# Performance work log

Hardware: AMD Instinct MI355X
Metric: run time of the kernel (lower is better)

The kernel has to match this reference:

```python
import jax, jax.numpy as jnp
from jax import lax
import numpy as np

D_MODEL = 2048
BATCH = 4
SEQ = 4096
DEPTH = 1

MLSTM_HEADS = 4
MLSTM_DK = 256
MLSTM_DV = 256
MLSTM_CONV = 4
MLSTM_CHUNK = 64
RWKV_HEADS = 16
RWKV_HEAD = 64
RWKV_WIDTH = RWKV_HEADS * RWKV_HEAD
W_LORA = 96
A_LORA = 96
G_LORA = 256
PEER_HEADS = 8
N_KEYS = 128
N_EXPERTS = N_KEYS * N_KEYS
PEER_TOPK = 16
D_KEY = 256
EXPERT_BLOCK = 128
RMS_EPS = 1e-6
GN_EPS = 64e-5
L2_EPS = 1e-12

MLSTM_QK = MLSTM_HEADS * MLSTM_DK
MLSTM_V = MLSTM_HEADS * MLSTM_DV
MLSTM_COLS = 2 * MLSTM_QK + 2 * MLSTM_V + 2 * MLSTM_HEADS
RWKV_COLS = 3 * RWKV_WIDTH + W_LORA + A_LORA + G_LORA
GATE_COLS = 2 * D_MODEL
D_IN = MLSTM_COLS + RWKV_COLS + GATE_COLS


def rms_norm(x, gain):
    xf = x.astype(jnp.float32)
    y = xf * lax.rsqrt(jnp.mean(xf * xf, axis=-1, keepdims=True) + RMS_EPS)
    return (y * gain.astype(jnp.float32)).astype(x.dtype)


def split_columns(p, sizes):
    offsets = np.cumsum(np.array(sizes))[:-1].tolist()
    return jnp.split(p, offsets, axis=-1)


def token_shift(p):
    return jnp.pad(p, ((0, 0), (1, 0), (0, 0)))[:, :-1]


def causal_depthwise_conv(p, w):
    K, C = w.shape
    return lax.conv_general_dilated(
        p, w[:, None, :].astype(p.dtype), window_strides=(1,), padding=[(K - 1, 0)],
        dimension_numbers=('NWC', 'WIO', 'NWC'), feature_group_count=C)


def mlstm_chunkwise(q, k, v, ig, lf):
    B, H, T, DK = q.shape
    DV = v.shape[-1]
    L = MLSTM_CHUNK
    NC = T // L
    q = q * DK ** -0.5
    causal = jnp.tril(jnp.ones((L, L), dtype=bool))

    def chunks(t):
        return jnp.moveaxis(t.reshape(B, H, NC, L, *t.shape[3:]), 2, 0)

    def step(carry, xs):
        C, n, m = carry
        qc, kc, vc, igc, lfc = xs
        b = jnp.cumsum(lfc, axis=-1)
        dmat = b[..., :, None] - b[..., None, :] + igc[..., None, :]
        dmat = jnp.where(causal, dmat, -jnp.inf)
        inter = b + m[..., None]
        m_t = jnp.maximum(inter, jnp.max(dmat, axis=-1))
        s = jnp.einsum('bhtd,bhsd->bhts', qc, kc) * jnp.exp(dmat - m_t[..., None])
        w_inter = jnp.exp(inter - m_t)
        num = (jnp.einsum('bhts,bhsv->bhtv', s, vc)
               + w_inter[..., None] * jnp.einsum('bhtd,bhdv->bhtv', qc, C))
        den = jnp.sum(s, axis=-1) + w_inter * jnp.einsum('bhtd,bhd->bht', qc, n)
        h = num / jnp.maximum(jnp.abs(den), jnp.exp(-m_t))[..., None]
        g_end = b[..., -1:] - b + igc
        m_new = jnp.maximum(b[..., -1] + m, jnp.max(g_end, axis=-1))
        decay = jnp.exp(b[..., -1] + m - m_new)
        ws = jnp.exp(g_end - m_new[..., None])
        C_new = decay[..., None, None] * C + jnp.einsum('bhsd,bhsv->bhdv', kc * ws[..., None], vc)
        n_new = decay[..., None] * n + jnp.einsum('bhsd,bhs->bhd', kc, ws)
        return (C_new, n_new, m_new), h

    init = (jnp.zeros((B, H, DK, DV), jnp.float32),
            jnp.zeros((B, H, DK), jnp.float32),
            jnp.zeros((B, H), jnp.float32))
    _, h = lax.scan(step, init, tuple(chunks(t) for t in (q, k, v, ig, lf)))
    return jnp.moveaxis(h, 0, 2).reshape(B, H, T, DV)


def mlstm_branch(p, conv_w, b_i, b_f):
    B, T, _ = p.shape
    qk, v, o, i_pre, f_pre = split_columns(p, (2 * MLSTM_QK, MLSTM_V, MLSTM_V, MLSTM_HEADS, MLSTM_HEADS))
    qk = jax.nn.silu(causal_depthwise_conv(qk, conv_w))
    q, k = jnp.split(qk, 2, axis=-1)

    def heads(t):
        return t.reshape(B, T, MLSTM_HEADS, -1).transpose(0, 2, 1, 3).astype(jnp.float32)

    ig = (i_pre + b_i).astype(jnp.float32).transpose(0, 2, 1)
    lf = jax.nn.log_sigmoid((f_pre + b_f).astype(jnp.float32)).transpose(0, 2, 1)
    h = mlstm_chunkwise(heads(q), heads(k), heads(v), ig, lf)
    h = h.transpose(0, 2, 1, 3).reshape(B, T, MLSTM_V).astype(p.dtype)
    return jax.nn.sigmoid(o) * h


def wkv7_scan(r, decay, k, v, aa, bb):
    B, T, H, N = r.shape
    xs = tuple(jnp.moveaxis(t, 1, 0) for t in (r, decay, k, v, aa, bb))

    def step(S, inp):
        r_t, w_t, k_t, v_t, a_t, b_t = inp
        sa = jnp.einsum('bhvk,bhk->bhv', S, a_t)
        S = (S * w_t[:, :, None, :] + sa[..., None] * b_t[:, :, None, :]
             + v_t[..., None] * k_t[:, :, None, :])
        return S, jnp.einsum('bhvk,bhk->bhv', S, r_t)

    _, y = lax.scan(step, jnp.zeros((B, H, N, N), jnp.float32), xs)
    return jnp.moveaxis(y, 0, 1)


def rwkv7_branch(p, mu, w0, w2, a0, a2, g2, k_k, k_a, r_k, ln_w, ln_b):
    B, T, _ = p.shape
    p = p + (token_shift(p) - p) * mu
    r, k, v, wl, al, gl = split_columns(p, (RWKV_WIDTH, RWKV_WIDTH, RWKV_WIDTH, W_LORA, A_LORA, G_LORA))
    w = -jax.nn.softplus(-(w0 + jnp.tanh(wl) @ w2).astype(jnp.float32)) - 0.5
    decay = jnp.exp(-jnp.exp(w))
    a = jax.nn.sigmoid((a0 + al @ a2).astype(jnp.float32))
    g = jax.nn.sigmoid(gl) @ g2

    def heads(t):
        return t.astype(jnp.float32).reshape(B, T, RWKV_HEADS, RWKV_HEAD)

    kk = heads(k * k_k)
    kk = kk / jnp.maximum(jnp.sqrt(jnp.sum(kk * kk, axis=-1, keepdims=True)), L2_EPS)
    k = k.astype(jnp.float32) * (1.0 + (a - 1.0) * k_a)
    rh, kh, vh = heads(r), heads(k), heads(v)
    y = wkv7_scan(rh, heads(decay), kh, vh, -kk, kk * heads(a))
    mean = jnp.mean(y, axis=-1, keepdims=True)
    var = jnp.mean(jnp.square(y - mean), axis=-1, keepdims=True)
    y = ((y - mean) * lax.rsqrt(var + GN_EPS)).reshape(B, T, RWKV_WIDTH)
    y = y * ln_w.astype(jnp.float32) + ln_b.astype(jnp.float32)
    bonus = jnp.sum(rh * kh * r_k.astype(jnp.float32), axis=-1, keepdims=True) * vh
    y = y + bonus.reshape(B, T, RWKV_WIDTH)
    return y.astype(p.dtype) * g


def peer_ffn(xn, w_query, sub_keys, expert_u, expert_v):
    B, T, D = xn.shape
    NT = B * T
    xt = xn.reshape(NT, D)
    q = (xt @ w_query).reshape(NT, PEER_HEADS, 2, D_KEY // 2).astype(jnp.float32)
    s = jnp.einsum('nhpd,pkd->nhpk', q, sub_keys.astype(jnp.float32))
    v1, i1 = lax.top_k(s[:, :, 0], PEER_TOPK)
    v2, i2 = lax.top_k(s[:, :, 1], PEER_TOPK)
    cand = (v1[..., :, None] + v2[..., None, :]).reshape(NT, PEER_HEADS, PEER_TOPK * PEER_TOPK)
    best, ci = lax.top_k(cand, PEER_TOPK)
    e1 = jnp.take_along_axis(i1, ci // PEER_TOPK, axis=-1)
    e2 = jnp.take_along_axis(i2, ci % PEER_TOPK, axis=-1)
    idx = e1 * N_KEYS + e2
    gate = jax.nn.softmax(best, axis=-1)
    NB = NT // EXPERT_BLOCK
    HK = PEER_HEADS * PEER_TOPK
    xb = xt.reshape(NB, EXPERT_BLOCK, D)
    ib = idx.reshape(NB, EXPERT_BLOCK, HK)
    gb = gate.reshape(NB, EXPERT_BLOCK, HK)

    def block(args):
        xc, ic, gc = args
        act = jax.nn.gelu(jnp.einsum('cd,ced->ce', xc, expert_u[ic]), approximate=False)
        return jnp.einsum('ce,ced->cd', (gc * act).astype(xc.dtype), expert_v[ic])

    return lax.map(block, (xb, ib, gb)).reshape(B, T, D)


def setup_inputs(seed: int = 0) -> dict:
    key = jax.random.key(seed)
    ks = jax.random.split(key, 32)
    L = DEPTH

    def nrm(k, shape, scale):
        return jax.random.normal(k, shape, jnp.float32) * scale

    return {
        "x": nrm(ks[0], (BATCH, SEQ, D_MODEL), 1.0),
        "norm_mix_gain": 1.0 + nrm(ks[1], (L, D_MODEL), 0.05),
        "w_in": nrm(ks[2], (L, D_MODEL, D_IN), D_MODEL ** -0.5),
        "mlstm_conv": nrm(ks[3], (L, MLSTM_CONV, 2 * MLSTM_QK), MLSTM_CONV ** -0.5),
        "mlstm_b_i": nrm(ks[4], (L, MLSTM_HEADS), 0.1),
        "mlstm_b_f": jnp.linspace(3.0, 6.0, MLSTM_HEADS, dtype=jnp.float32)[None] + nrm(ks[5], (L, MLSTM_HEADS), 0.1),
        "rwkv_mu": jax.random.uniform(ks[6], (L, RWKV_COLS), jnp.float32),
        "rwkv_w0": nrm(ks[7], (L, RWKV_WIDTH), 0.5),
        "rwkv_w2": nrm(ks[8], (L, W_LORA, RWKV_WIDTH), W_LORA ** -0.5),
        "rwkv_a0": nrm(ks[9], (L, RWKV_WIDTH), 0.1),
        "rwkv_a2": nrm(ks[10], (L, A_LORA, RWKV_WIDTH), A_LORA ** -0.5),
        "rwkv_g2": nrm(ks[11], (L, G_LORA, RWKV_WIDTH), G_LORA ** -0.5),
        "rwkv_k_k": 0.85 + nrm(ks[12], (L, RWKV_WIDTH), 0.1),
        "rwkv_k_a": 1.0 + nrm(ks[13], (L, RWKV_WIDTH), 0.1),
        "rwkv_r_k": nrm(ks[14], (L, RWKV_HEADS, RWKV_HEAD), 0.1),
        "rwkv_ln_w": 1.0 + nrm(ks[15], (L, RWKV_WIDTH), 0.05),
        "rwkv_ln_b": nrm(ks[16], (L, RWKV_WIDTH), 0.01),
        "proj_mlstm": nrm(ks[17], (L, MLSTM_V, D_MODEL), MLSTM_V ** -0.5),
        "proj_rwkv": nrm(ks[18], (L, RWKV_WIDTH, D_MODEL), RWKV_WIDTH ** -0.5),
        "w_out": nrm(ks[19], (L, D_MODEL, D_MODEL), D_MODEL ** -0.5),
        "norm_ffn_gain": 1.0 + nrm(ks[20], (L, D_MODEL), 0.05),
        "peer_w_query": nrm(ks[21], (L, D_MODEL, PEER_HEADS * D_KEY), D_MODEL ** -0.5),
        "peer_sub_keys": nrm(ks[22], (L, 2, N_KEYS, D_KEY // 2), (D_KEY // 2) ** -0.5),
        "peer_u": nrm(ks[23], (L, N_EXPERTS, D_MODEL), D_MODEL ** -0.5),
        "peer_v": nrm(ks[24], (L, N_EXPERTS, D_MODEL), 0.5 * PEER_HEADS ** -0.5),
        "norm_final_gain": 1.0 + nrm(ks[25], (D_MODEL,), 0.05),
    }


def reference(x, norm_mix_gain, w_in, mlstm_conv, mlstm_b_i, mlstm_b_f, rwkv_mu, rwkv_w0, rwkv_w2,
              rwkv_a0, rwkv_a2, rwkv_g2, rwkv_k_k, rwkv_k_a, rwkv_r_k, rwkv_ln_w, rwkv_ln_b,
              proj_mlstm, proj_rwkv, w_out, norm_ffn_gain, peer_w_query, peer_sub_keys,
              peer_u, peer_v, norm_final_gain):
    h = x
    for l in range(DEPTH):
        xn = rms_norm(h, norm_mix_gain[l])
        p = xn @ w_in[l]
        p_m, p_r, p_g = split_columns(p, (MLSTM_COLS, RWKV_COLS, GATE_COLS))
        y_m = mlstm_branch(p_m, mlstm_conv[l], mlstm_b_i[l], mlstm_b_f[l])
        y_r = rwkv7_branch(p_r, rwkv_mu[l], rwkv_w0[l], rwkv_w2[l], rwkv_a0[l], rwkv_a2[l],
                           rwkv_g2[l], rwkv_k_k[l], rwkv_k_a[l], rwkv_r_k[l], rwkv_ln_w[l], rwkv_ln_b[l])
        g_m, g_r = jnp.split(jax.nn.sigmoid(p_g), 2, axis=-1)
        mixed = g_m * (y_m @ proj_mlstm[l]) + g_r * (y_r @ proj_rwkv[l])
        h = h + mixed @ w_out[l]
        h = h + peer_ffn(rms_norm(h, norm_ffn_gain[l]), peer_w_query[l], peer_sub_keys[l],
                         peer_u[l], peer_v[l])
    return rms_norm(h, norm_final_gain)
```

## Files before the change

kernel.hip:

```cpp
#include <hip/hip_runtime.h>
#include <hip/hip_cooperative_groups.h>
#include <cstdio>
namespace cg = cooperative_groups;

#define LAS __attribute__((address_space(3)))
typedef unsigned short bf16_t;
typedef short bf16x8 __attribute__((ext_vector_type(8)));
typedef float f32x4 __attribute__((ext_vector_type(4)));
typedef unsigned u32x4 __attribute__((ext_vector_type(4)));
typedef unsigned u32x2 __attribute__((ext_vector_type(2)));

constexpr int NT = 16384, SEQ = 4096, DM = 2048;
constexpr int LDPM = 4096, LDPR = 3584, LDPG = 4096, N1 = 11776;
constexpr size_t MiB = 1024ull * 1024ull;
constexpr size_t OFF_PM = 0, OFF_PR = 128 * MiB, OFF_PG = 240 * MiB, OFF_XN = 368 * MiB, OFF_WINT = 432 * MiB, OFF_WTS = 478 * MiB;
constexpr size_t OFF_PMT = OFF_WTS, OFF_PRT = OFF_WTS + 4 * MiB, OFF_WOT = OFF_WTS + 8 * MiB, OFF_WQT = OFF_WTS + 16 * MiB, OFF_WAT = OFF_WTS + 24 * MiB,
                 OFF_G2T = OFF_WTS + 25 * MiB, OFF_SUBK = OFF_WTS + 25 * MiB + 512 * 1024, WS_NEED = OFF_WTS + 26 * MiB;
constexpr size_t OFF_QC = OFF_XN, OFF_KC = OFF_XN + 32 * MiB, OFF_YR = OFF_WINT, OFF_Q = OFF_XN, OFF_XN2 = OFF_PR, OFF_PU = OFF_PM, OFF_PV = OFF_PM + 2048, OFF_SUBBAR = OFF_SUBK + 192 * 1024, OFF_XBAR = OFF_SUBBAR + 256,
                 OFF_SCU = OFF_SUBK + 64 * 1024, OFF_SCV = OFF_SCU + 64 * 1024;
constexpr size_t DO_WLOG = 0, DO_AG = 32 * MiB, DO_GG = 64 * MiB, DO_ALORA = 96 * MiB, DO_GB = 112 * MiB, DO_GA = DO_GB + 256 * 1024, DO_GW = DO_GA + 256 * 1024;
constexpr int LDS_BYTES = 150528;
#define XCD_BAR_WORDS 3456

struct KP {
// ... 473 lines not shown
        *(u32x2*)(YR + (size_t)tok * 1024 + ch) = ov;
    }
}

typedef short v4i16_t __attribute__((ext_vector_type(4)));
__device__ __forceinline__ bf16x8 tr_frag(const LAS unsigned char* base, int stride_b, int krow0, int ncol0, int lane) {
    const int g = lane >> 4, q = (lane & 15) >> 2, pp = lane & 3;
    const LAS unsigned char* a0 = base + (krow0 + 8 * g + q) * stride_b + (ncol0 + 4 * pp) * 2;
    const v4i16_t x = __builtin_amdgcn_ds_read_tr16_b64_v4i16((LAS v4i16_t*)a0), y = __builtin_amdgcn_ds_read_tr16_b64_v4i16((LAS v4i16_t*)(a0 + 4 * stride_b));
    return (bf16x8){x[0], x[1], x[2], x[3], y[0], y[1], y[2], y[3]};
}
__device__ void mlstm_run(const KP& p, int item, LAS unsigned char* lds) {
    const int tid0 = tid_l();
    const int bh = item >> 3, b = bh >> 2, h = bh & 3, dv0 = (item & 7) * 32;
    const size_t tokbase = (size_t)b * SEQ;
    LAS bf16_t* Qs = (LAS bf16_t*)(lds + 0);
    LAS bf16_t* Ks = (LAS bf16_t*)(lds + 33792);
    LAS bf16_t* Vs = (LAS bf16_t*)(lds + 67584);
    LAS bf16_t* Vws = (LAS bf16_t*)(lds + 74752);
    LAS bf16_t* Ss = (LAS bf16_t*)(lds + 81920);
    LAS bf16_t* CT0 = (LAS bf16_t*)(lds + 91136);
    LAS bf16_t* Os = (LAS bf16_t*)(lds + 141824);
    LAS float* BC = (LAS float*)(lds + 146944);
    LAS float* GAs = (LAS float*)(lds + 147200);
    const bf16_t* QC = (const bf16_t*)(p.ws + OFF_QC); const bf16_t* KC = (const bf16_t*)(p.ws + OFF_KC);
    bf16_t* PM = (bf16_t*)(p.ws + OFF_PM);
    const float* GB = (const float*)((const unsigned char*)p.out + DO_GB); const float* GA = (const float*)((const unsigned char*)p.out + DO_GA); const float* GW = (const float*)((const unsigned char*)p.out + DO_GW);
    for (int i = tid0; i < 2 * 48 * 264 / 2; i += 512) ((LAS unsigned*)CT0)[i] = 0u;
    for (int i = tid0; i < 2 * 64 * 56 / 2; i += 512) ((LAS unsigned*)Vs)[i] = 0u;
    __syncthreads();
    if (tid0 < 64) Vs[tid0 * 56 + 32] = (bf16_t)0x3F80;
    f32x4 cacc[6];
#pragma unroll
    for (int i = 0; i < 6; ++i) cacc[i] = (f32x4){0.f, 0.f, 0.f, 0.f};
    u32x4 q4[4], k4[4], vo4; float gb = 0.f, ga = 0.f, gwv = 0.f;
#define ML_LOAD(c, TID) do { const int row_ = (TID) >> 3, pc_ = (TID) & 7; const size_t tk_ = tokbase + (size_t)(c) * 64; \
        const bf16_t* qp_ = QC + (tk_ + row_) * 1024 + h * 256 + pc_ * 32; const bf16_t* kp_ = KC + (tk_ + row_) * 1024 + h * 256 + pc_ * 32; \
        _Pragma("unroll") for (int i_ = 0; i_ < 4; ++i_) { q4[i_] = *(const u32x4*)(qp_ + 8 * i_); k4[i_] = *(const u32x4*)(kp_ + 8 * i_); } \
        const int sg_ = (TID) & 255, s_ = sg_ >> 2, g_ = sg_ & 3; \
        vo4 = *(const u32x4*)(PM + (tk_ + s_) * LDPM + ((TID) < 256 ? 2048 : 3072) + h * 256 + dv0 + 8 * g_); \
        gwv = GW[bh * SEQ + (c) * 64 + s_]; \
        if ((TID) < 64) { gb = GB[bh * SEQ + (c) * 64 + (TID)]; ga = GA[bh * SEQ + (c) * 64 + (TID)]; } } while (0)
    ML_LOAD(0, tid0);
    __syncthreads();
    int cur = 0;
    for (int c = 0; c < 64; ++c) {
        int tid = tid0; asm volatile("" : "+v"(tid));
        const int lane = tid & 63, w = tid >> 6, fr = lane & 15, fq = lane >> 4;
        LAS bf16_t* CTc = CT0 + cur * (48 * 264); LAS bf16_t* CTn = CT0 + (cur ^ 1) * (48 * 264);
        {
            const int row = tid >> 3, pc = tid & 7;
#pragma unroll
            for (int i = 0; i < 4; ++i) { *(LAS u32x4*)(Qs + row * 264 + pc * 32 + 8 * i) = q4[i]; *(LAS u32x4*)(Ks + row * 264 + pc * 32 + 8 * i) = k4[i]; }
            const int sg = tid & 255, s = sg >> 2, g = sg & 3;
            if (tid < 256) {
                *(LAS u32x4*)(Vs + s * 56 + 8 * g) = vo4;
                u32x4 wv;
#pragma unroll
                for (int e = 0; e < 4; ++e) wv[e] = cvt_pk_bf16(bflo(vo4[e]) * gwv, bfhi(vo4[e]) * gwv);
                *(LAS u32x4*)(Vws + s * 56 + 8 * g) = wv;
                if (g == 0) Vws[s * 56 + 32] = f2bf(gwv);
            } else {
                if (c > 0) { const u32x4 yv = *(const LAS u32x4*)(Os + s * 40 + 8 * g); *(u32x4*)(PM + (tokbase + (size_t)(c - 1) * 64 + s) * LDPM + 3072 + h * 256 + dv0 + 8 * g) = yv; }
                *(LAS u32x4*)(Os + s * 40 + 8 * g) = vo4;
            }
            if (tid < 64) { BC[tid] = gb; GAs[tid] = ga; }
        }
        asm volatile("" ::: "memory");
        if (c + 1 < 64) ML_LOAD(c + 1, tid);
        asm volatile("" ::: "memory");
        __syncthreads();
        {
            const int mt = w >> 1, ntb = (w & 1) * 2;
            f32x4 s0 = (f32x4){0.f, 0.f, 0.f, 0.f}, s1 = s0;
#pragma unroll
            for (int ks = 0; ks < 8; ++ks) {
                const bf16x8 a = *(const LAS bf16x8*)(Qs + (16 * mt + fr) * 264 + 32 * ks + 8 * fq);
                const bf16x8 b0 = *(const LAS bf16x8*)(Ks + (16 * ntb + fr) * 264 + 32 * ks + 8 * fq);
                const bf16x8 b1 = *(const LAS bf16x8*)(Ks + (16 * (ntb + 1) + fr) * 264 + 32 * ks + 8 * fq);
                s0 = __builtin_amdgcn_mfma_f32_16x16x32_bf16(a, b0, s0, 0, 0, 0);
                s1 = __builtin_amdgcn_mfma_f32_16x16x32_bf16(a, b1, s1, 0, 0, 0);
            }
            const int sA = 16 * ntb + fr, sB = sA + 16;
            const float gA = GAs[sA], gB = GAs[sB];
#pragma unroll
            for (int j = 0; j < 4; ++j) {
                const int t = 16 * mt + 4 * fq + j; const float bt = BC[t];
                const float vA = (sA <= t) ? s0[j] * __expf(bt + gA) : 0.f, vB = (sB <= t) ? s1[j] * __expf(bt + gB) : 0.f;
                Ss[t * 72 + sA] = f2bf(vA); Ss[t * 72 + sB] = f2bf(vB);
            }
        }
        __syncthreads();
        {
            const int mt = w >> 1, nt = w & 1;
            f32x4 aA = (f32x4){0.f, 0.f, 0.f, 0.f}, aB = aA, xA = aA, xB = aA;
#pragma unroll
            for (int ks = 0; ks < 2; ++ks) {
                const bf16x8 a = *(const LAS bf16x8*)(Ss + (16 * mt + fr) * 72 + 32 * ks + 8 * fq);
                const bf16x8 bm = tr_frag((const LAS unsigned char*)Vs, 112, 32 * ks, 16 * nt, lane);
                const bf16x8 bx = tr_frag((const LAS unsigned char*)Vs, 112, 32 * ks, 32, lane);
                aA = __builtin_amdgcn_mfma_f32_16x16x32_bf16(a, bm, aA, 0, 0, 0);
                xA = __builtin_amdgcn_mfma_f32_16x16x32_bf16(a, bx, xA, 0, 0, 0);
            }
#pragma unroll
            for (int ks = 0; ks < 8; ++ks) {
                const bf16x8 a = *(const LAS bf16x8*)(Qs + (16 * mt + fr) * 264 + 32 * ks + 8 * fq);
                const bf16x8 bm = *(const LAS bf16x8*)(CTc + (16 * nt + fr) * 264 + 32 * ks + 8 * fq);
                const bf16x8 bx = *(const LAS bf16x8*)(CTc + (32 + fr) * 264 + 32 * ks + 8 * fq);
                aB = __builtin_amdgcn_mfma_f32_16x16x32_bf16(a, bm, aB, 0, 0, 0);
                xB = __builtin_amdgcn_mfma_f32_16x16x32_bf16(a, bx, xB, 0, 0, 0);
            }
#pragma unroll
            for (int j = 0; j < 4; ++j) {
                const int t = 16 * mt + 4 * fq + j; const float eb = __expf(BC[t]);
                const float num = aA[j] + eb * aB[j];
                const float den = __shfl(xA[j] + eb * xB[j], lane & 48);
                const float hv = num / fmaxf(fabsf(den), 1.f);
                LAS bf16_t* op = Os + t * 40 + 16 * nt + fr;
                *op = f2bf(hv * sigm(bf2f(*op)));
            }
            const float decay = __expf(BC[63]);
            bf16x8 bw[3][2];
#pragma unroll
            for (int n3 = 0; n3 < 3; ++n3)
#pragma unroll
                for (int ks = 0; ks < 2; ++ks) bw[n3][ks] = tr_frag((const LAS unsigned char*)Vws, 112, 32 * ks, 16 * n3, lane);
#pragma unroll
            for (int m2 = 0; m2 < 2; ++m2) {
                const int mtk = 2 * w + m2;
                const bf16x8 ka0 = tr_frag((const LAS unsigned char*)Ks, 528, 0, 16 * mtk, lane), ka1 = tr_frag((const LAS unsigned char*)Ks, 528, 32, 16 * mtk, lane);
#pragma unroll
                for (int n3 = 0; n3 < 3; ++n3) {
                    f32x4 cc = cacc[m2 * 3 + n3] * decay;
                    cc = __builtin_amdgcn_mfma_f32_16x16x32_bf16(ka0, bw[n3][0], cc, 0, 0, 0);
                    cc = __builtin_amdgcn_mfma_f32_16x16x32_bf16(ka1, bw[n3][1], cc, 0, 0, 0);
                    cacc[m2 * 3 + n3] = cc;
                    u32x2 pk; pk.x = cvt_pk_bf16(cc[0], cc[1]); pk.y = cvt_pk_bf16(cc[2], cc[3]);
                    *(LAS u32x2*)(CTn + (16 * n3 + fr) * 264 + 16 * mtk + 4 * fq) = pk;
                }
            }
        }
        cur ^= 1;
        __syncthreads();
    }
    if (tid0 >= 256) { const int sg = tid0 & 255, s = sg >> 2, g = sg & 3; const u32x4 yv = *(const LAS u32x4*)(Os + s * 40 + 8 * g);
        *(u32x4*)(PM + (tokbase + (size_t)63 * 64 + s) * LDPM + 3072 + h * 256 + dv0 + 8 * g) = yv; }
#undef ML_LOAD
}

__device__ void phase_norm2(const KP& p) {
    const int tid = tid_l(), lane = tid & 63, G = gridDim.x, bid = blockIdx.x;
    rmsnorm_rows(p.out, p.g_ffn, (bf16_t*)(p.ws + OFF_XN2), bid * 8 + (tid >> 6), G * 8, lane);
}
__device__ void convert_tables(const KP& p, int gw, int nw) {
    const int lane = tid_l() & 63;
    for (int tb = 0; tb < 2; ++tb) {
        const float* src = tb ? p.peer_v : p.peer_u; unsigned char* dst = p.ws + (tb ? OFF_PV : OFF_PU); float* sc = (float*)(p.ws + (tb ? OFF_SCV : OFF_SCU));
        for (int row = gw; row < 16384; row += nw) {
            const float* sp = src + (size_t)row * DM + lane * 16;
            f32x4 v[8]; float am = 0.f;
#pragma unroll
            for (int i = 0; i < 2; ++i)
#pragma unroll
                for (int q = 0; q < 4; ++q) { v[i * 4 + q] = *(const f32x4*)(sp + i * 1024 + q * 4);
                    am = fmaxf(am, fmaxf(fmaxf(fabsf(v[i * 4 + q][0]), fabsf(v[i * 4 + q][1])), fmaxf(fabsf(v[i * 4 + q][2]), fabsf(v[i * 4 + q][3])))); }
            const unsigned amu = wave_max_u32(__float_as_uint(am));
            const float amax = __uint_as_float(amu);
            float scl = 1.f;
            if (amax > 0.f) scl = exp2f(floorf(log2f(240.f / amax)));
            if (lane == 0) sc[row] = 1.f / scl;
#pragma unroll
            for (int i = 0; i < 2; ++i) { u32x4 o;
#pragma unroll
                for (int q = 0; q < 4; ++q) { const f32x4 t = v[i * 4 + q] * scl; int w = __builtin_amdgcn_cvt_pk_fp8_f32(t[0], t[1], 0, false); w = __builtin_amdgcn_cvt_pk_fp8_f32(t[2], t[3], w, true); o[q] = (unsigned)w; }
                *(u32x4*)(dst + (size_t)row * 8192 + i * 1024 + lane * 16) = o; }
        }
    }
}

__device__ void phase_peer(const KP& p, LAS unsigned char* lds) {
    const int tid = tid_l(), lane = tid & 63, w = tid >> 6, fr = lane & 15, fq = lane >> 4;
    LAS unsigned* KEYS = (LAS unsigned*)lds;
    LAS int* TI = (LAS int*)(lds + 32768);
    LAS float* TG = (LAS float*)(lds + 49152);
    const bf16_t* Q = (const bf16_t*)(p.ws + OFF_Q);
    const bf16_t* SK = (const bf16_t*)(p.ws + OFF_SUBK);
    const bf16_t* XN2 = (const bf16_t*)(p.ws + OFF_XN2);
    const unsigned char* PU = p.ws + OFF_PU; const unsigned char* PV = p.ws + OFF_PV;
    const float* SCU = (const float*)(p.ws + OFF_SCU); const float* SCV = (const float*)(p.ws + OFF_SCV);
    float* out = p.out;
    LAS int* IJ = (LAS int*)(lds + 65536);
    int ci[4], cj[4]; bool cv[4];
#pragma unroll
    for (int m = 0; m < 4; ++m) { const int e = m * 16 + fr; int i = 0, base = 0;
        for (; i < 16; ++i) { const int cnt = 16 / (i + 1); if (e < base + cnt) break; base += cnt; }
        cv[m] = i < 16; ci[m] = cv[m] ? i : 0; cj[m] = cv[m] ? e - base : 0;
        if (w == 0 && fq == 0) IJ[e] = cv[m] ? ci[m] * 16 + cj[m] : 0; }
    const int pp_ = w >> 2, ntb = (w & 3) * 2;
    bf16x8 bfr[2][4];
#pragma unroll
    for (int n = 0; n < 2; ++n)
#pragma unroll
        for (int ks = 0; ks < 4; ++ks) bfr[n][ks] = *(const bf16x8*)(SK + (size_t)(pp_ * 128 + 16 * (ntb + n) + fr) * 128 + 32 * ks + 8 * fq);
    __syncthreads();
    for (int tile = blockIdx.x; tile < NT / 32; tile += gridDim.x) {
        const int tk0 = tile * 32;
        bf16x8 afn[2][4];
#pragma unroll
        for (int mt = 0; mt < 2; ++mt)
#pragma unroll
            for (int ks = 0; ks < 4; ++ks) afn[mt][ks] = *(const bf16x8*)(Q + (size_t)(tk0 + 16 * mt + fr) * DM + pp_ * 128 + 32 * ks + 8 * fq);
        for (int h = 0; h < 8; ++h) {
            {
                bf16x8 af[2][4];
#pragma unroll
                for (int mt = 0; mt < 2; ++mt)
#pragma unroll
                    for (int ks = 0; ks < 4; ++ks) af[mt][ks] = afn[mt][ks];
                if (h + 1 < 8) {
#pragma unroll
                    for (int mt = 0; mt < 2; ++mt)
#pragma unroll
                        for (int ks = 0; ks < 4; ++ks) afn[mt][ks] = *(const bf16x8*)(Q + (size_t)(tk0 + 16 * mt + fr) * DM + (h + 1) * 256 + pp_ * 128 + 32 * ks + 8 * fq);
                }
                f32x4 acc[2][2];
#pragma unroll
                for (int a_ = 0; a_ < 2; ++a_)
#pragma unroll
                    for (int b_ = 0; b_ < 2; ++b_) acc[a_][b_] = (f32x4){0.f, 0.f, 0.f, 0.f};
#pragma unroll
                for (int ks = 0; ks < 4; ++ks)
#pragma unroll
                    for (int mt = 0; mt < 2; ++mt)
#pragma unroll
                        for (int n = 0; n < 2; ++n) acc[mt][n] = __builtin_amdgcn_mfma_f32_16x16x32_bf16(af[mt][ks], bfr[n][ks], acc[mt][n], 0, 0, 0);
#pragma unroll
                for (int mt = 0; mt < 2; ++mt)
#pragma unroll
                    for (int n = 0; n < 2; ++n)
#pragma unroll
                        for (int j = 0; j < 4; ++j) { const int tokl = 16 * mt + 4 * fq + j, key = 16 * (ntb + n) + fr;
                            KEYS[(tokl * 2 + pp_) * 128 + key] = (ordf(acc[mt][n][j]) & ~0x7Fu) | (unsigned)key; }
            }
            __syncthreads();
            {
                const int tokl = 4 * w + fq, rb = lane & 48;
                unsigned top[2];
#pragma unroll
                for (int pp = 0; pp < 2; ++pp) {
                    unsigned kx[8];
#pragma unroll
                    for (int m = 0; m < 8; ++m) kx[m] = KEYS[(tokl * 2 + pp) * 128 + fr + 16 * m];
                    unsigned tp = 0u;
                    for (int it = 0; it < 16; ++it) {
                        unsigned M = max(max(max(kx[0], kx[1]), max(kx[2], kx[3])), max(max(kx[4], kx[5]), max(kx[6], kx[7])));
                        M = max(M, dppu<0xB1>(M)); M = max(M, dppu<0x4E>(M)); M = max(M, dppu<0x141>(M)); M = max(M, dppu<0x140>(M));
                        if (fr == it) tp = M;
#pragma unroll
                        for (int m = 0; m < 8; ++m) kx[m] = (kx[m] == M) ? 0u : kx[m];
                    }
                    top[pp] = tp;
                }
                unsigned cnd[4];
#pragma unroll
                for (int m = 0; m < 4; ++m) {
                    const float v1 = unordf((unsigned)__shfl((int)top[0], rb + ci[m]) & ~0x7Fu), v2 = unordf((unsigned)__shfl((int)top[1], rb + cj[m]) & ~0x7Fu);
                    cnd[m] = cv[m] ? ((ordf(v1 + v2) & ~0x3Fu) | (unsigned)(m * 16 + fr)) : 0u;
                }
                unsigned best = 0u;
                for (int it = 0; it < 16; ++it) {
                    unsigned M = max(max(cnd[0], cnd[1]), max(cnd[2], cnd[3]));
                    M = max(M, dppu<0xB1>(M)); M = max(M, dppu<0x4E>(M)); M = max(M, dppu<0x141>(M)); M = max(M, dppu<0x140>(M));
                    if (fr == it) best = M;
#pragma unroll
                    for (int m = 0; m < 4; ++m) cnd[m] = (cnd[m] == M) ? 0u : cnd[m];
                }
                const int ij = IJ[best & 0x3Fu];
                const float bv = unordf(best & ~0x3Fu);
                const int e1 = __shfl((int)top[0], rb + (ij >> 4)) & 0x7F, e2 = __shfl((int)top[1], rb + (ij & 15)) & 0x7F;
                const float mx = __shfl(bv, rb);
                const float ev = __expf(bv - mx);
                const float sum = red16(ev);
                TI[tokl * 128 + h * 16 + fr] = e1 * 128 + e2; TG[tokl * 128 + h * 16 + fr] = ev / sum;
            }
            __syncthreads();
        }
        for (int q = 0; q < 4; ++q) {
            const int tokl = 4 * w + q; const size_t tok = (size_t)tk0 + tokl;
            float xv[32], acc[32];
#pragma unroll
            for (int i = 0; i < 2; ++i)
#pragma unroll
                for (int hh = 0; hh < 2; ++hh) { const u32x4 x4 = *(const u32x4*)(XN2 + tok * DM + i * 1024 + lane * 16 + hh * 8);
#pragma unroll
                    for (int e = 0; e < 4; ++e) { xv[i * 16 + hh * 8 + 2 * e] = bflo(x4[e]); xv[i * 16 + hh * 8 + 2 * e + 1] = bfhi(x4[e]); } }
#pragma unroll
            for (int i = 0; i < 32; ++i) acc[i] = 0.f;
#pragma unroll 4
            for (int e = 0; e < 128; ++e) {
                const int idx = __builtin_amdgcn_readfirstlane(TI[tokl * 128 + e]);
                const float gate = __builtin_bit_cast(float, __builtin_amdgcn_readfirstlane(__builtin_bit_cast(int, TG[tokl * 128 + e])));
                const unsigned char* up = PU + (size_t)idx * 8192 + lane * 16; const unsigned char* vp = PV + (size_t)idx * 8192 + lane * 16;
                u32x4 u4[2], v4[2];
                u4[0] = *(const u32x4*)up; u4[1] = *(const u32x4*)(up + 1024); v4[0] = *(const u32x4*)vp; v4[1] = *(const u32x4*)(vp + 1024);
                const float su = SCU[idx], sv = SCV[idx];
                float d0 = 0.f, d1 = 0.f, d2 = 0.f, d3 = 0.f;
#pragma unroll
                for (int i = 0; i < 2; ++i)
#pragma unroll
                    for (int k = 0; k < 4; ++k) { const f32x2_t lo = __builtin_amdgcn_cvt_pk_f32_fp8((int)u4[i][k], false), hi = __builtin_amdgcn_cvt_pk_f32_fp8((int)u4[i][k], true);
                        d0 += xv[i * 16 + 4 * k] * lo.x; d1 += xv[i * 16 + 4 * k + 1] * lo.y; d2 += xv[i * 16 + 4 * k + 2] * hi.x; d3 += xv[i * 16 + 4 * k + 3] * hi.y; }
                const float act = wave_sum((d0 + d1) + (d2 + d3)) * su;
                const float coef = gate * 0.5f * act * (1.f + erff(act * 0.70710678118f)) * sv;
#pragma unroll
                for (int i = 0; i < 2; ++i)
#pragma unroll
                    for (int k = 0; k < 4; ++k) { const f32x2_t lo = __builtin_amdgcn_cvt_pk_f32_fp8((int)v4[i][k], false), hi = __builtin_amdgcn_cvt_pk_f32_fp8((int)v4[i][k], true);
                        acc[i * 16 + 4 * k] += coef * lo.x; acc[i * 16 + 4 * k + 1] += coef * lo.y; acc[i * 16 + 4 * k + 2] += coef * hi.x; acc[i * 16 + 4 * k + 3] += coef * hi.y; }
            }
            float ss = 0.f;
            float* orow = out + tok * DM + lane * 16;
#pragma unroll
            for (int i = 0; i < 2; ++i)
#pragma unroll
                for (int k = 0; k < 4; ++k) { const f32x4 h0 = *(const f32x4*)(orow + i * 1024 + 4 * k);
#pragma unroll
                    for (int j = 0; j < 4; ++j) { acc[i * 16 + 4 * k + j] += h0[j]; ss += acc[i * 16 + 4 * k + j] * acc[i * 16 + 4 * k + j]; } }
            ss = wave_sum(ss);
            const float r = rsqrtf(ss * (1.f / DM) + 1e-6f);
#pragma unroll
            for (int i = 0; i < 2; ++i)
#pragma unroll
                for (int k = 0; k < 4; ++k) { const f32x4 g0 = *(const f32x4*)(p.g_final + i * 1024 + lane * 16 + 4 * k); f32x4 o0;
#pragma unroll
                    for (int j = 0; j < 4; ++j) o0[j] = acc[i * 16 + 4 * k + j] * r * g0[j];
                    *(f32x4*)(orow + i * 1024 + 4 * k) = o0; }
        }
        __syncthreads();
    }
}

#define XB_TMO      128
#define XB_XCNT(j)  (256  + 64 * (j))
#define XB_XSUB(j)  (1280 + 64 * (j))
#define XB_XGEN(j)  (2304 + 64 * (j))
#define XB_TOP      3328
#define XB_TOPGEN   3392
#define XB_SPIN_CAP (1u << 18)
__device__ __forceinline__ unsigned xb_ld(unsigned* p)              { return __hip_atomic_load(p, __ATOMIC_RELAXED, __HIP_MEMORY_SCOPE_AGENT); }
__device__ __forceinline__ unsigned xb_add(unsigned* p, unsigned v) { return __hip_atomic_fetch_add(p, v, __ATOMIC_RELAXED, __HIP_MEMORY_SCOPE_AGENT); }
__device__ __forceinline__ unsigned xb_xcc_id() { return (unsigned)__builtin_amdgcn_s_getreg((3 << 11) | 20) & 0xFu; }
#define XB_SPIN(cond, bar) do { unsigned _sp = 0; while (cond) { __builtin_amdgcn_s_sleep(1); \
    if ((++_sp & 255u) == 0u) { if (xb_ld(&(bar)[XB_TMO])) break; if (_sp > XB_SPIN_CAP) { atomicAdd(&(bar)[XB_TMO], 1u); break; } } } } while (0)
struct XcdBarrier { unsigned* bar; unsigned x; volatile LAS unsigned* st; };
__device__ __forceinline__ XcdBarrier xcd_barrier_post(unsigned* bar, volatile LAS unsigned* st) {
    XcdBarrier b; b.bar = bar; b.x = xb_xcc_id(); b.st = st;
    if (threadIdx.x == 0) (void)xb_add(&bar[XB_XCNT(b.x)], 1u);
    return b;
}
__device__ __forceinline__ void xcd_barrier_complete(unsigned* bar, unsigned x, unsigned& nloc, unsigned& nx) {
    const unsigned G = gridDim.x * gridDim.y * gridDim.z;
    unsigned sum, cnt, mine, sp = 0u;
    for (;;) {
        sum = 0u; cnt = 0u; mine = 0u;
#pragma unroll
        for (unsigned j = 0; j < 16; ++j) { const unsigned c = xb_ld(&bar[XB_XCNT(j)]); sum += c; cnt += (c > 0u) ? 1u : 0u; mine = (j == x) ? c : mine; }
        if (sum == G) break;
        __builtin_amdgcn_s_sleep(1);
        if ((++sp & 255u) == 0u) { if (xb_ld(&bar[XB_TMO])) break; if (sp > XB_SPIN_CAP) { atomicAdd(&bar[XB_TMO], 1u); break; } }
    }
    nloc = mine > 0u ? mine : 1u; nx = cnt > 0u ? cnt : 1u;
}
__device__ __forceinline__ void xcd_barrier(const XcdBarrier& b) {
    asm volatile("s_waitcnt vmcnt(0)" ::: "memory");
    __syncthreads();
    if (threadIdx.x == 0) {
        unsigned* bar = b.bar;
        __builtin_amdgcn_s_waitcnt(0);
        unsigned nloc = b.st[0], nx = b.st[1];
        if (nloc == 0u) { xcd_barrier_complete(bar, b.x, nloc, nx); b.st[0] = nloc; b.st[1] = nx; }
        const unsigned old = xb_add(&bar[XB_XSUB(b.x)], 1u);
        const unsigned gen = old / nloc;
        if (old + 1u == (gen + 1u) * nloc) {
            __builtin_amdgcn_fence(__ATOMIC_RELEASE, "agent");
            asm volatile("s_waitcnt vmcnt(0)" ::: "memory");
            const unsigned og = xb_add(&bar[XB_TOP], 1u);
            const unsigned tg = og / nx;
            if (og + 1u == (tg + 1u) * nx) xb_add(&bar[XB_TOPGEN], 1u);
            else XB_SPIN(xb_ld(&bar[XB_TOPGEN]) == tg, bar);
            __builtin_amdgcn_fence(__ATOMIC_ACQUIRE, "agent");
            xb_add(&bar[XB_XGEN(b.x)], 1u);
            asm volatile("s_waitcnt vmcnt(0)" ::: "memory");
        } else {
            XB_SPIN(xb_ld(&bar[XB_XGEN(b.x)]) == gen, bar);
            __builtin_amdgcn_fence(__ATOMIC_ACQUIRE, "agent");
            asm volatile("s_waitcnt vmcnt(0)" ::: "memory");
        }
    }
    __syncthreads();
}

__global__ void __launch_bounds__(512) fwd_megakernel(KP p) {
    extern __shared__ __attribute__((aligned(16))) unsigned char smem[];
    LAS unsigned char* lds = (LAS unsigned char*)smem;
    cg::grid_group grid = cg::this_grid();
#define GRID_SYNC() do { asm volatile("s_waitcnt vmcnt(0) lgkmcnt(0)" ::: "memory"); __syncthreads(); grid.sync(); asm volatile("" ::: "memory"); } while (0)
    const int G = gridDim.x, bid = blockIdx.x;
    unsigned char* ws = p.ws; unsigned char* dob = (unsigned char*)p.out;

#define RUN_GEMM(MODE, ...) do { unsigned char* ws = lp(p.ws); unsigned char* dob = lp((unsigned char*)p.out); const pg8::Gemm g_ = pg8::Gemm{__VA_ARGS__}; pg8::StaticOrder S_; S_.init(g_.M, g_.N, G, bid); \
        const pg8::Epi<MODE> E_{ws, dob, p.x, p.w0, p.a0}; pg8::gemm_phase(lds, g_, S_, E_); } while (0)
    volatile LAS unsigned* xst = (volatile LAS unsigned*)(lds + 150512);
    if (threadIdx.x < 4) xst[threadIdx.x] = 0u;
    phase_prep(p, lds);
    GRID_SYNC();
    const XcdBarrier xbar = xcd_barrier_post((unsigned*)(p.ws + OFF_XBAR), xst);
#define XSYNC() do { xcd_barrier(xbar); asm volatile("" ::: "memory"); } while (0)
    RUN_GEMM(0, (const bf16_t*)(ws + OFF_XN), (const bf16_t*)(ws + OFF_WINT), NT, N1, 2048, 2048, 2048);
    XSYNC();
    phase_lora_prep(p);
    XSYNC();
    RUN_GEMM(1, (const bf16_t*)(dob + DO_ALORA), (const bf16_t*)(ws + OFF_WAT), NT, 2048, 256, 512, 256);
    RUN_GEMM(2, (const bf16_t*)(dob + DO_ALORA) + 256, (const bf16_t*)(ws + OFF_G2T), NT, 1024, 256, 512, 256);
    XSYNC();
    if (bid < 128) rwkv_scan(p, bid, lds);
    else {
        mlstm_run(p, bid - 128, lds);
        convert_tables(p, (bid - 128) * 8 + (tid_l() >> 6), 1024);
        __builtin_amdgcn_fence(__ATOMIC_RELEASE, "agent"); __syncthreads();
        if (threadIdx.x == 0) { unsigned* cnt = (unsigned*)(p.ws + OFF_SUBBAR); __hip_atomic_fetch_add(cnt, 1u, __ATOMIC_RELAXED, __HIP_MEMORY_SCOPE_AGENT);
            while (__hip_atomic_load(cnt, __ATOMIC_RELAXED, __HIP_MEMORY_SCOPE_AGENT) < 128u) __builtin_amdgcn_s_sleep(2); }
        __syncthreads(); __builtin_amdgcn_fence(__ATOMIC_ACQUIRE, "agent");
        { unsigned char* ws = lp(p.ws); unsigned char* dob = lp((unsigned char*)p.out); const pg8::Gemm g_ = pg8::Gemm{(const bf16_t*)(ws + OFF_PM) + 3072, (const bf16_t*)(ws + OFF_PMT), NT, 2048, 1024, LDPM, 1024};
          pg8::StaticOrder S_; S_.init(g_.M, g_.N, 128, bid - 128); const pg8::Epi<3> E_{ws, dob, p.x, p.w0, p.a0}; pg8::gemm_phase(lds, g_, S_, E_); }
    }
    XSYNC();
    phase_rwkv_post(p);
    XSYNC();
    RUN_GEMM(4, (const bf16_t*)(ws + OFF_YR), (const bf16_t*)(ws + OFF_PRT), NT, 2048, 1024, 1024, 1024);
    XSYNC();
    RUN_GEMM(5, (const bf16_t*)(ws + OFF_PG), (const bf16_t*)(ws + OFF_WOT), NT, 2048, 2048, LDPG, 2048);
    XSYNC();
    phase_norm2(p);
    XSYNC();
    RUN_GEMM(6, (const bf16_t*)(ws + OFF_XN2), (const bf16_t*)(ws + OFF_WQT), NT, 2048, 2048, 2048, 2048);
    XSYNC();
    phase_peer(p, lds);
}

extern "C" void kernel_launch(void* const* d_in, const int* in_sizes, int n_in, void* d_out, int out_size, void* d_ws, size_t ws_size, hipStream_t stream) {
    static int grid_blocks = 0;
    if (grid_blocks == 0) {
        if (n_in != 26 || out_size != NT * DM || ws_size < WS_NEED) { fprintf(stderr, "kernel_launch: unexpected shapes: n_in %d out %d ws %zu (need %zu)\n", n_in, out_size, ws_size, (size_t)WS_NEED); grid_blocks = -1; return; }
        int dev = 0, cus = 0, per_cu = 0;
        hipGetDevice(&dev);
        hipDeviceGetAttribute(&cus, hipDeviceAttributeMultiprocessorCount, dev);
        if (hipFuncSetAttribute((const void*)fwd_megakernel, hipFuncAttributeMaxDynamicSharedMemorySize, LDS_BYTES) != hipSuccess) { fprintf(stderr, "kernel_launch: hipFuncSetAttribute failed\n"); grid_blocks = -1; return; }
        hipOccupancyMaxActiveBlocksPerMultiprocessor(&per_cu, (const void*)fwd_megakernel, 512, LDS_BYTES);
        if (per_cu < 1) { fprintf(stderr, "kernel_launch: occupancy query says %d blocks per CU\n", per_cu); per_cu = 1; }
        (void)hipGetLastError();
        grid_blocks = cus * 1;
    }
    if (grid_blocks < 0) return;
    KP p{};
    const float** pp = (const float**)&p;
    for (int i = 0; i < 26; ++i) pp[i] = (const float*)d_in[i];
    p.out = (float*)d_out; p.ws = (unsigned char*)d_ws;
    void* args[] = {&p};
    hipError_t e = hipLaunchCooperativeKernel((void*)fwd_megakernel, dim3(grid_blocks), dim3(512), args, LDS_BYTES, stream);
    if (e != hipSuccess) fprintf(stderr, "cooperative launch failed: %s (grid %d)\n", hipGetErrorString(e), grid_blocks);
}
```

Before: 3.497 ms.

## Store PEER expert tables in FP6 instead of FP8 and unpack via LDS permutation

Expert U/V rows are now quantised to FP6 (e2m3-style, scale target 7.5) with the hardware 32-element pack/unpack conversions. This cuts per-expert gather bytes from 2048 to 1536 per row per table. Because the packed FP6 element order does not match the contiguous layout, a per-lane permutation is derived once at startup by round-tripping known values. The activation vector and the output accumulator are staged through LDS so each lane's register order matches the unpacked FP6 order. It lowers memory traffic in the gather-bound PEER loop at the cost of lower precision (3 mantissa bits, smaller range), extra LDS traffic, and reliance on an inferred lane-permutation mapping.

```diff
diff --git a/kernel.hip b/kernel.hip
--- a/kernel.hip
+++ b/kernel.hip
@@ -649,28 +649,33 @@
     const int tid = tid_l(), lane = tid & 63, G = gridDim.x, bid = blockIdx.x;
     rmsnorm_rows(p.out, p.g_ffn, (bf16_t*)(p.ws + OFF_XN2), bid * 8 + (tid >> 6), G * 8, lane);
 }
+typedef float v16f_t __attribute__((ext_vector_type(16)));
+typedef float v32f_t __attribute__((ext_vector_type(32)));
+typedef unsigned v6u_t __attribute__((ext_vector_type(6)));
 __device__ void convert_tables(const KP& p, int gw, int nw) {
     const int lane = tid_l() & 63;
     for (int tb = 0; tb < 2; ++tb) {
         const float* src = tb ? p.peer_v : p.peer_u; unsigned char* dst = p.ws + (tb ? OFF_PV : OFF_PU); float* sc = (float*)(p.ws + (tb ? OFF_SCV : OFF_SCU));
         for (int row = gw; row < 16384; row += nw) {
-            const float* sp = src + (size_t)row * DM + lane * 16;
+            const float* sp = src + (size_t)row * DM + lane * 32;
             f32x4 v[8]; float am = 0.f;
 #pragma unroll
-            for (int i = 0; i < 2; ++i)
-#pragma unroll
-                for (int q = 0; q < 4; ++q) { v[i * 4 + q] = *(const f32x4*)(sp + i * 1024 + q * 4);
-                    am = fmaxf(am, fmaxf(fmaxf(fabsf(v[i * 4 + q][0]), fabsf(v[i * 4 + q][1])), fmaxf(fabsf(v[i * 4 + q][2]), fabsf(v[i * 4 + q][3])))); }
+            for (int q = 0; q < 8; ++q) { v[q] = *(const f32x4*)(sp + q * 4);
+                am = fmaxf(am, fmaxf(fmaxf(fabsf(v[q][0]), fabsf(v[q][1])), fmaxf(fabsf(v[q][2]), fabsf(v[q][3])))); }
             const unsigned amu = wave_max_u32(__float_as_uint(am));
             const float amax = __uint_as_float(amu);
             float scl = 1.f;
-            if (amax > 0.f) scl = exp2f(floorf(log2f(240.f / amax)));
+            if (amax > 0.f) scl = exp2f(floorf(log2f(7.5f / amax)));
             if (lane == 0) sc[row] = 1.f / scl;
-#pragma unroll
-            for (int i = 0; i < 2; ++i) { u32x4 o;
-#pragma unroll
-                for (int q = 0; q < 4; ++q) { const f32x4 t = v[i * 4 + q] * scl; int w = __builtin_amdgcn_cvt_pk_fp8_f32(t[0], t[1], 0, false); w = __builtin_amdgcn_cvt_pk_fp8_f32(t[2], t[3], w, true); o[q] = (unsigned)w; }
-                *(u32x4*)(dst + (size_t)row * 8192 + i * 1024 + lane * 16) = o; }
+            v16f_t xa, xb;
+#pragma unroll
+            for (int q = 0; q < 4; ++q)
+#pragma unroll
+                for (int j = 0; j < 4; ++j) { xa[q * 4 + j] = v[q][j] * scl; xb[q * 4 + j] = v[4 + q][j] * scl; }
+            const v6u_t pk = __builtin_amdgcn_cvt_scalef32_2xpk16_fp6_f32(xa, xb, 1.0f);
+            unsigned char* dp = dst + (size_t)row * 8192 + lane * 8;
+#pragma unroll
+            for (int k = 0; k < 3; ++k) { u32x2 o; o.x = pk[2 * k]; o.y = pk[2 * k + 1]; *(u32x2*)(dp + k * 512) = o; }
         }
     }
 }
@@ -700,6 +705,18 @@
 #pragma unroll
         for (int ks = 0; ks < 4; ++ks) bfr[n][ks] = *(const bf16x8*)(SK + (size_t)(pp_ * 128 + 16 * (ntb + n) + fr) * 128 + 32 * ks + 8 * fq);
     __syncthreads();
+    LAS float* xs = (LAS float*)(lds + 66048) + w * 2048;
+    int soff[32];
+    {
+        v16f_t ta, tb;
+#pragma unroll
+        for (int i = 0; i < 16; ++i) { ta[i] = 0.125f * i; tb[i] = (i < 8) ? 2.f + 0.25f * i : 4.f + 0.5f * (i - 8); }
+        const v6u_t pk = __builtin_amdgcn_cvt_scalef32_2xpk16_fp6_f32(ta, tb, 1.0f);
+        const v32f_t un = __builtin_amdgcn_cvt_scalef32_pk32_f32_fp6(pk, 1.0f);
+#pragma unroll
+        for (int m = 0; m < 32; ++m) { const float val = un[m]; const float c = val < 2.f ? val * 8.f : (val < 4.f ? 16.f + (val - 2.f) * 4.f : 24.f + (val - 4.f) * 2.f);
+            soff[m] = 32 * lane + ((int)(c + 0.5f) & 31); }
+    }
     for (int tile = blockIdx.x; tile < NT / 32; tile += gridDim.x) {
         const int tk0 = tile * 32;
         bf16x8 afn[2][4];
@@ -784,54 +801,42 @@
         }
         for (int q = 0; q < 4; ++q) {
             const int tokl = 4 * w + q; const size_t tok = (size_t)tk0 + tokl;
+#pragma unroll
+            for (int i = 0; i < 4; ++i) { const u32x4 x4 = *(const u32x4*)(XN2 + tok * DM + i * 512 + lane * 8);
+                *(LAS f32x4*)(xs + i * 512 + lane * 8) = (f32x4){bflo(x4[0]), bfhi(x4[0]), bflo(x4[1]), bfhi(x4[1])}; *(LAS f32x4*)(xs + i * 512 + lane * 8 + 4) = (f32x4){bflo(x4[2]), bfhi(x4[2]), bflo(x4[3]), bfhi(x4[3])}; }
             float xv[32], acc[32];
 #pragma unroll
-            for (int i = 0; i < 2; ++i)
-#pragma unroll
-                for (int hh = 0; hh < 2; ++hh) { const u32x4 x4 = *(const u32x4*)(XN2 + tok * DM + i * 1024 + lane * 16 + hh * 8);
-#pragma unroll
-                    for (int e = 0; e < 4; ++e) { xv[i * 16 + hh * 8 + 2 * e] = bflo(x4[e]); xv[i * 16 + hh * 8 + 2 * e + 1] = bfhi(x4[e]); } }
-#pragma unroll
-            for (int i = 0; i < 32; ++i) acc[i] = 0.f;
-#pragma unroll 4
+            for (int m = 0; m < 32; ++m) { xv[m] = xs[soff[m]]; acc[m] = 0.f; }
+#pragma unroll 2
             for (int e = 0; e < 128; ++e) {
                 const int idx = __builtin_amdgcn_readfirstlane(TI[tokl * 128 + e]);
                 const float gate = __builtin_bit_cast(float, __builtin_amdgcn_readfirstlane(__builtin_bit_cast(int, TG[tokl * 128 + e])));
-                const unsigned char* up = PU + (size_t)idx * 8192 + lane * 16; const unsigned char* vp = PV + (size_t)idx * 8192 + lane * 16;
-                u32x4 u4[2], v4[2];
-                u4[0] = *(const u32x4*)up; u4[1] = *(const u32x4*)(up + 1024); v4[0] = *(const u32x4*)vp; v4[1] = *(const u32x4*)(vp + 1024);
+                const unsigned char* up = PU + (size_t)idx * 8192 + lane * 8; const unsigned char* vp = PV + (size_t)idx * 8192 + lane * 8;
+                const u32x2 u0 = *(const u32x2*)up, u1 = *(const u32x2*)(up + 512), u2 = *(const u32x2*)(up + 1024);
+                const u32x2 v0 = *(const u32x2*)vp, v1 = *(const u32x2*)(vp + 512), v2 = *(const u32x2*)(vp + 1024);
                 const float su = SCU[idx], sv = SCV[idx];
+                const v32f_t uf = __builtin_amdgcn_cvt_scalef32_pk32_f32_fp6((v6u_t){u0.x, u0.y, u1.x, u1.y, u2.x, u2.y}, 1.0f);
                 float d0 = 0.f, d1 = 0.f, d2 = 0.f, d3 = 0.f;
 #pragma unroll
-                for (int i = 0; i < 2; ++i)
-#pragma unroll
-                    for (int k = 0; k < 4; ++k) { const f32x2_t lo = __builtin_amdgcn_cvt_pk_f32_fp8((int)u4[i][k], false), hi = __builtin_amdgcn_cvt_pk_f32_fp8((int)u4[i][k], true);
-                        d0 += xv[i * 16 + 4 * k] * lo.x; d1 += xv[i * 16 + 4 * k + 1] * lo.y; d2 += xv[i * 16 + 4 * k + 2] * hi.x; d3 += xv[i * 16 + 4 * k + 3] * hi.y; }
+                for (int m = 0; m < 8; ++m) { d0 += xv[4 * m] * uf[4 * m]; d1 += xv[4 * m + 1] * uf[4 * m + 1]; d2 += xv[4 * m + 2] * uf[4 * m + 2]; d3 += xv[4 * m + 3] * uf[4 * m + 3]; }
                 const float act = wave_sum((d0 + d1) + (d2 + d3)) * su;
                 const float coef = gate * 0.5f * act * (1.f + erff(act * 0.70710678118f)) * sv;
-#pragma unroll
-                for (int i = 0; i < 2; ++i)
-#pragma unroll
-                    for (int k = 0; k < 4; ++k) { const f32x2_t lo = __builtin_amdgcn_cvt_pk_f32_fp8((int)v4[i][k], false), hi = __builtin_amdgcn_cvt_pk_f32_fp8((int)v4[i][k], true);
-                        acc[i * 16 + 4 * k] += coef * lo.x; acc[i * 16 + 4 * k + 1] += coef * lo.y; acc[i * 16 + 4 * k + 2] += coef * hi.x; acc[i * 16 + 4 * k + 3] += coef * hi.y; }
-            }
+                const v32f_t vf = __builtin_amdgcn_cvt_scalef32_pk32_f32_fp6((v6u_t){v0.x, v0.y, v1.x, v1.y, v2.x, v2.y}, 1.0f);
+#pragma unroll
+                for (int m = 0; m < 32; ++m) acc[m] += coef * vf[m];
+            }
+#pragma unroll
+            for (int m = 0; m < 32; ++m) xs[soff[m]] = acc[m];
             float ss = 0.f;
-            float* orow = out + tok * DM + lane * 16;
-#pragma unroll
-            for (int i = 0; i < 2; ++i)
-#pragma unroll
-                for (int k = 0; k < 4; ++k) { const f32x4 h0 = *(const f32x4*)(orow + i * 1024 + 4 * k);
-#pragma unroll
-                    for (int j = 0; j < 4; ++j) { acc[i * 16 + 4 * k + j] += h0[j]; ss += acc[i * 16 + 4 * k + j] * acc[i * 16 + 4 * k + j]; } }
+            float* orow = out + tok * DM;
+            f32x4 hv[8];
+#pragma unroll
+            for (int i = 0; i < 8; ++i) { const f32x4 pa = *(const LAS f32x4*)(xs + i * 256 + lane * 4); const f32x4 h0 = *(const f32x4*)(orow + i * 256 + lane * 4);
+                hv[i] = pa + h0; ss += hv[i][0] * hv[i][0] + hv[i][1] * hv[i][1] + hv[i][2] * hv[i][2] + hv[i][3] * hv[i][3]; }
             ss = wave_sum(ss);
             const float r = rsqrtf(ss * (1.f / DM) + 1e-6f);
 #pragma unroll
-            for (int i = 0; i < 2; ++i)
-#pragma unroll
-                for (int k = 0; k < 4; ++k) { const f32x4 g0 = *(const f32x4*)(p.g_final + i * 1024 + lane * 16 + 4 * k); f32x4 o0;
-#pragma unroll
-                    for (int j = 0; j < 4; ++j) o0[j] = acc[i * 16 + 4 * k + j] * r * g0[j];
-                    *(f32x4*)(orow + i * 1024 + 4 * k) = o0; }
+            for (int i = 0; i < 8; ++i) { const f32x4 g0 = *(const f32x4*)(p.g_final + i * 256 + lane * 4); *(f32x4*)(orow + i * 256 + lane * 4) = hv[i] * r * g0; }
         }
         __syncthreads();
     }
```

After: 3.359 ms. 1.04x faster.
